# Performance work log

Hardware: AMD Instinct MI355X
Metric: run time of the kernel (lower is better)

## Reference

```python
import math
import jax, jax.numpy as jnp
from jax import lax

D_MODEL = 2048
BATCH = 4
SEQ = 4096
DEPTH = 2

GRID_W = 64
CTX_LEN = 256
ATTN_WIDTH = D_MODEL // 2
DA_HEAD_DIM = 128
DA_HEADS = ATTN_WIDTH // (2 * DA_HEAD_DIM)
SSM_WIDTH = D_MODEL // 4
SSM_GROUP = 16
SSM_GROUPS = SSM_WIDTH // SSM_GROUP
SSM_STATE = 64
FOURIER_WIDTH = D_MODEL - ATTN_WIDTH - SSM_WIDTH
FOURIER_HEADS = 4
FOURIER_GROUP = FOURIER_WIDTH // FOURIER_HEADS
MIX_WIDTH = ATTN_WIDTH + SSM_WIDTH + FOURIER_WIDTH
IN_WIDTH = 3 * ATTN_WIDTH + SSM_WIDTH + FOURIER_WIDTH
D_FF = -(-8 * D_MODEL // (3 * 256)) * 256
N_MOD = 6
Q_BLOCK = 128
ROPE_BASE = 10000.0
ROPE_PAIRS = DA_HEAD_DIM // 4
NORM_EPS = 1e-6
SUBLN_EPS = 1e-5
DT_MIN = 1e-3
DT_MAX = 1e-1
C_SCALE = 0.5


def rmsnorm(x, g, eps=NORM_EPS):
    xf = x.astype(jnp.float32)
    y = xf * lax.rsqrt(jnp.mean(xf * xf, axis=-1, keepdims=True) + eps)
    return (y * g.astype(jnp.float32)).astype(x.dtype)


def rope_tables(n_tokens):
    rows = n_tokens // GRID_W
    r = jnp.broadcast_to(jnp.arange(rows, dtype=jnp.float32)[:, None], (rows, GRID_W)).reshape(-1)
    col = jnp.broadcast_to(jnp.arange(GRID_W, dtype=jnp.float32)[None, :], (rows, GRID_W)).reshape(-1)
    inv = ROPE_BASE ** (-jnp.arange(ROPE_PAIRS, dtype=jnp.float32) / ROPE_PAIRS)
    ang = jnp.stack([r[:, None] * inv, col[:, None] * inv], axis=1)
    return jnp.cos(ang), jnp.sin(ang)


def apply_rope2d(x, cos, sin):
    b, t, h, m, d = x.shape
    xf = x.astype(jnp.float32).reshape(b, t, h, m, 2, 2, ROPE_PAIRS)
    x1, x2 = xf[..., 0, :], xf[..., 1, :]
    cs = cos[None, :, None, None]
    sn = sin[None, :, None, None]
    out = jnp.stack([x1 * cs - x2 * sn, x2 * cs + x1 * sn], axis=-2)
    return out.reshape(b, t, h, m, d).astype(x.dtype)


def diff_attend(q, k, v, lam):
    s = jnp.einsum('bqhcd,bkhcd->bhcqk', q, k).astype(jnp.float32) * (DA_HEAD_DIM ** -0.5)
    p = jax.nn.softmax(s, axis=-1)
    a = p[:, :, 0] - lam * p[:, :, 1]
    return jnp.einsum('bhqk,bkhe->bqhe', a.astype(v.dtype), v)


def diff_attention(q, k, v, qc, kc, vc, lam_q1, lam_k1, lam_q2, lam_k2, g_subln, lam_init, cos, sin, need_ctx):
    f32 = jnp.float32
    b, t = q.shape[:2]
    lam = (jnp.exp(jnp.sum(lam_q1.astype(f32) * lam_k1.astype(f32)))
           - jnp.exp(jnp.sum(lam_q2.astype(f32) * lam_k2.astype(f32))) + lam_init)
    q = apply_rope2d(q, cos, sin)
    k = apply_rope2d(k, cos, sin)
    k_all = jnp.concatenate([kc, k], axis=1)
    v_all = jnp.concatenate([vc, v], axis=1)
    nq = t // Q_BLOCK
    qb = q.reshape(b, nq, Q_BLOCK, DA_HEADS, 2, DA_HEAD_DIM).swapaxes(0, 1)
    o = lax.map(lambda blk: diff_attend(blk, k_all, v_all, lam), qb)
    o = o.swapaxes(0, 1).reshape(b, t, DA_HEADS, 2 * DA_HEAD_DIM)

    def finish(o_):
        return (rmsnorm(o_, g_subln, SUBLN_EPS) * (1.0 - lam_init)).reshape(o_.shape[0], o_.shape[1], ATTN_WIDTH)

    out = finish(o)
    out_c = finish(diff_attend(qc, kc, vc, lam)) if need_ctx else None
    return out, out_c


def _scan_combine(left, right):
    a1, b1 = left
    a2, b2 = right
    return a1 * a2, a2 * b1 + b2


def linear_recurrence(a_bar, bu, reverse):
    a_full = jnp.broadcast_to(a_bar, bu.shape)
    return lax.associative_scan(_scan_combine, (a_full, bu), reverse=reverse, axis=1)[1]


def s5_bidirectional(u, uc, a_re, a_im, log_dt, b_re, b_im, c_re, c_im, d_skip, w_glu, b_glu, need_ctx):
    f32 = jnp.float32
    bsz, t = u.shape[:2]
    ug = u.astype(f32).reshape(bsz, t, SSM_GROUPS, SSM_GROUP)
    ucg = uc.astype(f32).reshape(bsz, uc.shape[1], SSM_GROUPS, SSM_GROUP)
    dsk = d_skip.astype(f32).reshape(SSM_GROUPS, SSM_GROUP)
    y = dsk * ug
    yc = dsk * ucg if need_ctx else None
    u_cplx = ug.astype(jnp.complex64)
    uc_cplx = ucg.astype(jnp.complex64)
    for direction in range(2):
        rev = direction == 1
        lam_a = lax.complex(a_re[direction].astype(f32), a_im[direction].astype(f32))
        dt = jnp.exp(log_dt[direction].astype(f32))[:, None]
        a_bar = jnp.exp(lam_a * dt)
        b_bar = ((a_bar - 1.0) / lam_a)[:, :, None] * lax.complex(b_re[direction].astype(f32), b_im[direction].astype(f32))
        c_mat = lax.complex(c_re[direction].astype(f32), c_im[direction].astype(f32))
        h_ctx = linear_recurrence(a_bar, jnp.einsum('btgh,gph->btgp', uc_cplx, b_bar), rev)
        h0 = h_ctx[:, 0] if rev else h_ctx[:, -1]
        bu = jnp.einsum('btgh,gph->btgp', u_cplx, b_bar)
        edge = -1 if rev else 0
        bu = bu.at[:, edge].add(a_bar * h0)
        h = linear_recurrence(a_bar, bu, rev)
        y = y + jnp.real(jnp.einsum('btgp,ghp->btgh', h, c_mat))
        if need_ctx:
            yc = yc + jnp.real(jnp.einsum('btgp,ghp->btgh', h_ctx, c_mat))

    def glu(yy):
        g = jax.nn.gelu(yy.reshape(yy.shape[0], yy.shape[1], SSM_WIDTH))
        return g * jax.nn.sigmoid(g @ w_glu.astype(f32) + b_glu.astype(f32))

    out = glu(y).astype(u.dtype)
    out_c = glu(yc).astype(uc.dtype) if need_ctx else None
    return out, out_c


def fourier_mix(u, w_four, b_four):
    bsz, t = u.shape[:2]
    ug = u.astype(jnp.float32).reshape(bsz, t, FOURIER_HEADS, FOURIER_GROUP)
    mixed = jnp.real(jnp.fft.fft2(ug, axes=(1, 3), norm='ortho')).astype(u.dtype)
    out = jnp.einsum('btgc,gcd->btgd', mixed, w_four) + b_four
    return out.reshape(bsz, t, FOURIER_WIDTH)


def split_in(z):
    b, t = z.shape[:2]
    q = z[..., :ATTN_WIDTH].reshape(b, t, DA_HEADS, 2, DA_HEAD_DIM)
    k = z[..., ATTN_WIDTH:2 * ATTN_WIDTH].reshape(b, t, DA_HEADS, 2, DA_HEAD_DIM)
    v = z[..., 2 * ATTN_WIDTH:3 * ATTN_WIDTH].reshape(b, t, DA_HEADS, 2 * DA_HEAD_DIM)
    u_ssm = z[..., 3 * ATTN_WIDTH:3 * ATTN_WIDTH + SSM_WIDTH]
    u_four = z[..., 3 * ATTN_WIDTH + SSM_WIDTH:]
    return q, k, v, u_ssm, u_four


def swiglu(h, w_gate, w_up, w_down):
    return (jax.nn.silu(h @ w_gate) * (h @ w_up)) @ w_down


def setup_inputs(seed: int = 0) -> dict:
    key = jax.random.key(seed)
    ks = jax.random.split(key, 32)
    f32 = jnp.float32
    L, D, G, P, H = DEPTH, D_MODEL, SSM_GROUPS, SSM_STATE, SSM_GROUP

    def nrm(k, shape, scale):
        return jax.random.normal(k, shape, f32) * scale

    n_idx = jnp.arange(P, dtype=f32)
    return {
        'x': nrm(ks[0], (BATCH, SEQ, D), 1.0),
        'c': nrm(ks[1], (BATCH, D), 1.0),
        'ctx': nrm(ks[2], (BATCH, CTX_LEN, D), 1.0),
        'c_ctx': nrm(ks[3], (D,), 1.0),
        'w_mod': nrm(ks[4], (L, D, N_MOD * D), D ** -0.5),
        'b_mod': nrm(ks[5], (L, N_MOD * D), 0.01),
        'g_mix_pre': 1.0 + nrm(ks[6], (L, D), 0.02),
        'g_mix_post': 1.0 + nrm(ks[7], (L, D), 0.02),
        'g_ffn_pre': 1.0 + nrm(ks[8], (L, D), 0.02),
        'g_ffn_post': 1.0 + nrm(ks[9], (L, D), 0.02),
        'w_in': nrm(ks[10], (L, D, IN_WIDTH), D ** -0.5),
        'w_out': nrm(ks[11], (L, MIX_WIDTH, D), MIX_WIDTH ** -0.5),
        'lam_q1': nrm(ks[12], (L, DA_HEAD_DIM), 0.1),
        'lam_k1': nrm(ks[13], (L, DA_HEAD_DIM), 0.1),
        'lam_q2': nrm(ks[14], (L, DA_HEAD_DIM), 0.1),
        'lam_k2': nrm(ks[15], (L, DA_HEAD_DIM), 0.1),
        'g_subln': 1.0 + nrm(ks[16], (L, 2 * DA_HEAD_DIM), 0.02),
        'ssm_a_re': -0.5 + nrm(ks[17], (L, 2, G, P), 0.01),
        'ssm_a_im': math.pi * n_idx + nrm(ks[18], (L, 2, G, P), 0.01),
        'ssm_log_dt': jax.random.uniform(ks[19], (L, 2, G), f32, minval=math.log(DT_MIN), maxval=math.log(DT_MAX)),
        'ssm_b_re': nrm(ks[20], (L, 2, G, P, H), (2 * H) ** -0.5),
        'ssm_b_im': nrm(ks[21], (L, 2, G, P, H), (2 * H) ** -0.5),
        'ssm_c_re': nrm(ks[22], (L, 2, G, H, P), C_SCALE),
        'ssm_c_im': nrm(ks[23], (L, 2, G, H, P), C_SCALE),
        'ssm_d': nrm(ks[24], (L, SSM_WIDTH), 1.0),
        'w_glu': nrm(ks[25], (L, SSM_WIDTH, SSM_WIDTH), SSM_WIDTH ** -0.5),
        'b_glu': nrm(ks[26], (L, SSM_WIDTH), 0.01),
        'w_four': nrm(ks[27], (L, FOURIER_HEADS, FOURIER_GROUP, FOURIER_GROUP), FOURIER_GROUP ** -0.5),
        'b_four': nrm(ks[28], (L, FOURIER_HEADS, FOURIER_GROUP), 0.01),
        'w_gate': nrm(ks[29], (L, D, D_FF), D ** -0.5),
        'w_up': nrm(ks[30], (L, D, D_FF), D ** -0.5),
        'w_down': nrm(ks[31], (L, D_FF, D), D_FF ** -0.5),
    }


def reference(x, c, ctx, c_ctx, w_mod, b_mod, g_mix_pre, g_mix_post, g_ffn_pre, g_ffn_post, w_in, w_out,
              lam_q1, lam_k1, lam_q2, lam_k2, g_subln, ssm_a_re, ssm_a_im, ssm_log_dt, ssm_b_re, ssm_b_im,
              ssm_c_re, ssm_c_im, ssm_d, w_glu, b_glu, w_four, b_four, w_gate, w_up, w_down):
    n_tok = x.shape[1]
    cos, sin = rope_tables(n_tok)
    xl, xc = x, ctx
    for l in range(DEPTH):
        need_ctx = l < DEPTH - 1
        lam_init = 0.8 - 0.6 * math.exp(-0.3 * l)
        m = (jax.nn.silu(c) @ w_mod[l] + b_mod[l]).reshape(c.shape[0], 1, N_MOD, D_MODEL)
        mc = (jax.nn.silu(c_ctx) @ w_mod[l] + b_mod[l]).reshape(1, 1, N_MOD, D_MODEL)

        h = rmsnorm(xl, g_mix_pre[l]) * (1.0 + m[:, :, 1]) + m[:, :, 0]
        hc = rmsnorm(xc, g_mix_pre[l]) * (1.0 + mc[:, :, 1]) + mc[:, :, 0]
        q, k, v, u_ssm, u_four = split_in(h @ w_in[l])
        qc, kc, vc, uc_ssm, uc_four = split_in(hc @ w_in[l])
        att, att_c = diff_attention(q, k, v, qc, kc, vc, lam_q1[l], lam_k1[l], lam_q2[l], lam_k2[l],
                                    g_subln[l], lam_init, cos, sin, need_ctx)
        ssm, ssm_c = s5_bidirectional(u_ssm, uc_ssm, ssm_a_re[l], ssm_a_im[l], ssm_log_dt[l], ssm_b_re[l],
                                      ssm_b_im[l], ssm_c_re[l], ssm_c_im[l], ssm_d[l], w_glu[l], b_glu[l], need_ctx)
        four = fourier_mix(u_four, w_four[l], b_four[l])
        mix = jnp.concatenate([att, ssm, four], axis=-1) @ w_out[l]
        xl = xl + m[:, :, 2] * rmsnorm(mix, g_mix_post[l])

        f = swiglu(rmsnorm(xl, g_ffn_pre[l]) * (1.0 + m[:, :, 4]) + m[:, :, 3], w_gate[l], w_up[l], w_down[l])
        xl = xl + m[:, :, 5] * rmsnorm(f, g_ffn_post[l])

        if need_ctx:
            four_c = fourier_mix(uc_four, w_four[l], b_four[l])
            mix_c = jnp.concatenate([att_c, ssm_c, four_c], axis=-1) @ w_out[l]
            xc = xc + mc[:, :, 2] * rmsnorm(mix_c, g_mix_post[l])
            fc = swiglu(rmsnorm(xc, g_ffn_pre[l]) * (1.0 + mc[:, :, 4]) + mc[:, :, 3], w_gate[l], w_up[l], w_down[l])
            xc = xc + mc[:, :, 5] * rmsnorm(fc, g_ffn_post[l])
    return xl
```

## Files before the change

### kernel.hip

```cpp
#include <hip/hip_runtime.h>
#include <hip/hip_cooperative_groups.h>
#include <cstdio>
#include <cstdint>
namespace cg = cooperative_groups;

typedef unsigned short bf16_t;
using bf16x8 = __attribute__((ext_vector_type(8))) short;
using s16x4  = __attribute__((ext_vector_type(4))) short;
using f32x4  = __attribute__((ext_vector_type(4))) float;
using f32x16 = __attribute__((ext_vector_type(16))) float;
using u32x4  = __attribute__((ext_vector_type(4))) unsigned;
using u32x2  = __attribute__((ext_vector_type(2))) unsigned;
#define LAS __attribute__((address_space(3)))

constexpr int NB = 4, SEQ = 4096, CTXL = 256, TPB = SEQ + CTXL  , TT = NB * TPB  ;
constexpr int DM = 2048, NIN = 4608, DFF = 5632, NMODC = 6 * DM  ;
constexpr int NTHREADS = 512, SHM_BYTES = 131072;

constexpr size_t al256(size_t x) { return (x + 255) / 256 * 256; }
constexpr size_t OFF_X    = 0;
constexpr size_t OFF_WIN  = OFF_X + (size_t)TT * DM * 4;
constexpr size_t OFF_WOUT = OFF_WIN + (size_t)NIN * DM * 2;
constexpr size_t OFF_WGU  = OFF_WOUT + (size_t)DM * DM * 2;
constexpr size_t OFF_WD   = OFF_WGU + (size_t)2 * DFF * DM * 2;
constexpr size_t OFF_WGLU = OFF_WD + (size_t)DM * DFF * 2;
constexpr size_t OFF_DFTL = OFF_WGLU + (size_t)512 * 512 * 2;
constexpr size_t OFF_DFTC = OFF_DFTL + (size_t)2 * 4096 * 4096 * 2;
constexpr size_t OFF_MP   = OFF_DFTC + (size_t)2 * 256 * 256 * 2;
constexpr size_t OFF_MOD  = OFF_MP + (size_t)16 * 5 * 24576 * 4;
constexpr size_t OFF_ROPE = OFF_MOD + (size_t)2 * 5 * NMODC * 4;
constexpr size_t OFF_WCS  = OFF_ROPE + (size_t)2 * 64 * 32 * 4;
constexpr size_t OFF_PW   = OFF_WCS + (size_t)2 * 2 * 4 * 128 * 128 * 4;
constexpr size_t OFF_BB   = OFF_PW + (size_t)2 * 32 * 2 * 33 * 64 * 8;
constexpr size_t OFF_MK   = OFF_BB + (size_t)2 * 32 * 2 * 64 * 16 * 8;
constexpr size_t OFF_TF   = OFF_MK + (size_t)2 * 32 * 2 * 32 * 256 * 4;
constexpr size_t OFF_EM   = OFF_TF + (size_t)32 * 512 * 768 * 2;
constexpr size_t OFF_BAR  = OFF_EM + (size_t)32 * 256 * 512 * 2;
constexpr size_t OFF_HN   = OFF_BAR + 16384;
constexpr size_t OFF_Z1   = OFF_HN + (size_t)TT * DM * 2;
constexpr size_t Z1_Q = 0, Z1_K = (size_t)TT * 1024 * 2, Z1_V = 2 * Z1_K;
constexpr size_t OFF_Z2   = OFF_Z1 + (size_t)TT * DM * 4;
constexpr size_t Z2_FC = 0, Z2_FS = Z2_FC + (size_t)TT * 512 * 4;
constexpr size_t Z2_UG = Z2_FS + (size_t)TT * 512 * 4;
constexpr size_t Z2_SB = Z2_UG + (size_t)32 * 768 * 768 * 2;
constexpr size_t Z2_CAT = Z2_SB + (size_t)32 * 768 * 256 * 4;
constexpr size_t Z2_GG = Z2_CAT + (size_t)TT * DM * 2;
constexpr size_t Z2_END = Z2_GG + (size_t)TT * 512 * 2;
constexpr size_t Z2_SIZE = Z2_END > (size_t)TT * DFF * 2 ? Z2_END : (size_t)TT * DFF * 2;
constexpr size_t WS_NEED = OFF_Z2 + Z2_SIZE;
static_assert(WS_NEED <= (size_t)805306368, "workspace over 768 MiB");


struct Params {
  const float *x, *c, *ctx, *c_ctx, *w_mod, *b_mod, *g_mix_pre, *g_mix_post, *g_ffn_pre, *g_ffn_post, *w_in, *w_out;
  const float *lam_q1, *lam_k1, *lam_q2, *lam_k2, *g_subln, *ssm_a_re, *ssm_a_im, *ssm_log_dt, *ssm_b_re, *ssm_b_im;
  const float *ssm_c_re, *ssm_c_im, *ssm_d, *w_glu, *b_glu, *w_four, *b_four, *w_gate, *w_up, *w_down;
  float* out; char* ws;
};

__device__ __forceinline__ unsigned cvtpk(float lo, float hi) { unsigned r; asm volatile("v_cvt_pk_bf16_f32 %0, %1, %2" : "=v"(r) : "v"(lo), "v"(hi)); return r; }
__device__ __forceinline__ float bf2f(unsigned short b) { return __uint_as_float((unsigned)b << 16); }
__device__ __forceinline__ float wave_sum(float v) {
  v += __shfl_xor(v, 32); v += __shfl_xor(v, 16); v += __shfl_xor(v, 8); v += __shfl_xor(v, 4); v += __shfl_xor(v, 2); v += __shfl_xor(v, 1); return v;
}
__device__ __forceinline__ void my_sincos(float x, float& s, float& c) {
  const double xd = (double)x; const double kd = rint(xd * 0.63661977236758134); const double r = xd - kd * 1.5707963267948966;
  const double r2 = r * r;
  const double sn = r * (1.0 - r2 / 6.0 * (1.0 - r2 / 20.0 * (1.0 - r2 / 42.0 * (1.0 - r2 / 72.0 * (1.0 - r2 / 110.0 * (1.0 - r2 / 156.0))))));
  const double cs = 1.0 - r2 / 2.0 * (1.0 - r2 / 12.0 * (1.0 - r2 / 30.0 * (1.0 - r2 / 56.0 * (1.0 - r2 / 90.0 * (1.0 - r2 / 132.0)))));
  const int q = ((int)kd) & 3;
  const double ss = (q == 0) ? sn : (q == 1) ? cs : (q == 2) ? -sn : -cs;
  const double cc = (q == 0) ? cs : (q == 1) ? -sn : (q == 2) ? -cs : sn;
  s = (float)ss; c = (float)cc;
}
__device__ __forceinline__ float sigmoidf_(float x) { return 1.f / (1.f + __expf(-x)); }
__device__ __forceinline__ float gelu_tanh(float y) { const float u = 0.7978845608028654f * (y + 0.044715f * y * y * y); return y * sigmoidf_(2.f * u); }

namespace gm {
constexpr int BM = 256, BK = 64, HALF = 128, HTB = HALF * BK * 2, NXCD = 8, WGM = 8;
__device__ __forceinline__ int lds_byte(int r, int c) { const int st = (r >> 4) * 2 + (c >> 5), rr = r & 15, cc = c & 31, ob = rr * 64 + cc * 2; return st * 1024 + (ob ^ (((ob >> 9) & 1) << 5)); }
__device__ __forceinline__ void stage_rc(int b, int& R, int& C) { const int st = b / 1024, sb = b % 1024, swz = sb ^ (((sb >> 9) & 1) << 5); R = (st >> 1) * 16 + swz / 64; C = (st & 1) * 32 + (swz % 64) / 2; }
__device__ __forceinline__ void tile_of(int wgid, int nM, int nN, int& pm, int& pn) {
  const int nwg = nM * nN; { const int q = nwg / NXCD, r = nwg % NXCD, xcd = wgid % NXCD, off = wgid / NXCD; wgid = (xcd < r ? xcd * (q + 1) : r * (q + 1) + (xcd - r) * q) + off; }
  const int nig = WGM * nN, gid = wgid / nig, fm = gid * WGM, gsz = (nM - fm) < WGM ? (nM - fm) : WGM;
  pm = fm + ((wgid % nig) % gsz); pn = (wgid % nig) / gsz;
}
struct Unit { int pm, pn; };

template <bool SWAP, class Epi, class Sched>
__device__ __forceinline__ void gemm_phase(LAS unsigned char* lds, const int lda, const int ldb, const int K, const Sched& S, const Epi& E) {
  int tid_ = threadIdx.x; asm volatile("" : "+v"(tid_));
  const int tid = tid_, wid = __builtin_amdgcn_readfirstlane(tid >> 6), lane = tid & 63, wr = wid >> 2, wc = wid & 3, fr = lane & 15, fq = lane >> 4;
  const int nt = K / BK;
  unsigned voffA[2], voffB[2];
#pragma unroll
  for (int i = 0; i < 2; ++i) { int R, C; stage_rc(tid * 16 + i * 8192, R, C); voffA[i] = (unsigned)(R * lda + C) * 2u; voffB[i] = (unsigned)(R * ldb + C) * 2u; }
  const size_t kstep = (size_t)(BK * 2), hstepA = (size_t)HALF * lda * 2, hstepB = (size_t)HALF * ldb * 2;
  const unsigned ldsw = (unsigned)wid * 1024u;
  const int aoff = lds_byte(wr * 64 + fr, fq * 8), boff = lds_byte(wc * 32 + fr, fq * 8);
#define PG8_SA(b, h) (((b) * 2 + (h)) * HTB)
#define PG8_SB(b, h) ((4 + (b) * 2 + (h)) * HTB)
#define PG8_STAGE(bufoff, gbase, voff) do { _Pragma("unroll") for (int _i = 0; _i < 2; ++_i) \
    __builtin_amdgcn_global_load_lds((const unsigned*)((const char*)(gbase) + (voff)[_i]), (LAS unsigned*)(lds + (bufoff) + ldsw + _i * 8192), 16, 0, 0); } while (0)
#define PG8_LDA(dst, b, h) do { _Pragma("unroll") for (int m = 0; m < 4; ++m) _Pragma("unroll") for (int k = 0; k < 2; ++k) dst[m][k] = *(const LAS bf16x8*)(lds + PG8_SA(b, h) + aoff + m * 2048 + k * 1024); } while (0)
#define PG8_LDB(dst, b, h) do { _Pragma("unroll") for (int n = 0; n < 2; ++n) _Pragma("unroll") for (int k = 0; k < 2; ++k) dst[n][k] = *(const LAS bf16x8*)(lds + PG8_SB(b, h) + boff + n * 2048 + k * 1024); } while (0)
#define PG8_MMA(ai, bj, At, Bt) do { __builtin_amdgcn_s_setprio(1); _Pragma("unroll") for (int m = 0; m < 4; ++m) _Pragma("unroll") for (int n = 0; n < 2; ++n) _Pragma("unroll") for (int k = 0; k < 2; ++k) \
    acc[ai][bj][m][n] = SWAP ? __builtin_amdgcn_mfma_f32_16x16x32_bf16(Bt[n][k], At[m][k], acc[ai][bj][m][n], 0, 0, 0) \
                             : __builtin_amdgcn_mfma_f32_16x16x32_bf16(At[m][k], Bt[n][k], acc[ai][bj][m][n], 0, 0, 0); __builtin_amdgcn_s_setprio(0); } while (0)
#define PG8_WAIT_V(n) asm volatile("s_waitcnt vmcnt(" #n ")" ::: "memory")
#define PG8_WAIT_L(n) asm volatile("s_waitcnt lgkmcnt(" #n ")" ::: "memory")
#define PG8_BAR __builtin_amdgcn_s_barrier()
#define PG8_SCHED __builtin_amdgcn_sched_barrier(0)
  Unit cur, nxt; int ui = 0;
  if (!S.next(0, cur)) return;
  f32x4 acc[2][2][4][2];
#pragma unroll
// ... 324 lines not shown
      for (int k = 0; k < 128; ++k) { const f32x4 w = *(const f32x4*)(wp + (size_t)k * NMODC);
#pragma unroll
        for (int v = 0; v < 5; ++v) a[v] += w * lds[v * DM + ks * 128 + k]; }
#pragma unroll
      for (int v = 0; v < 5; ++v) *(f32x4*)(MP + ((size_t)ks * 5 + v) * 24576 + gc) = a[v];
    }
  }
  __syncthreads();
  {
    float* rc = (float*)(p.ws + OFF_ROPE); float* rs = rc + 64 * 32;
    for (long i = c.gtid; i < 64 * 32; i += c.nthr) { const int pos = (int)(i >> 5), pp = (int)(i & 31);
      const float inv = (float)exp2(-(double)pp / 32.0 * 13.287712379549449); float s, cc; my_sincos((float)pos * inv, s, cc); rc[i] = cc; rs[i] = s; }
  }
  {
    bf16_t* DL = (bf16_t*)(p.ws + OFF_DFTL);
    for (long i = c.gtid; i < 2L * 4096 * 512; i += c.nthr) { const int part = (int)(i >> 21), k = (int)((i >> 9) & 4095), t0 = (int)(i & 511) * 8; float v[8];
#pragma unroll
      for (int j = 0; j < 8; ++j) { const float ph = (float)((k * (t0 + j)) & 4095) * (1.f / 4096.f); v[j] = (part ? __builtin_amdgcn_sinf(ph) : __builtin_amdgcn_cosf(ph)) * (1.f / 64.f); }
      u32x4 w = {cvtpk(v[0], v[1]), cvtpk(v[2], v[3]), cvtpk(v[4], v[5]), cvtpk(v[6], v[7])}; *(u32x4*)(DL + i * 8) = w; }
    bf16_t* DC = (bf16_t*)(p.ws + OFF_DFTC);
    for (long i = c.gtid; i < 2L * 256 * 32; i += c.nthr) { const int part = (int)(i >> 13), k = (int)((i >> 5) & 255), t0 = (int)(i & 31) * 8; float v[8];
#pragma unroll
      for (int j = 0; j < 8; ++j) { const float ph = (float)((k * (t0 + j)) & 255) * (1.f / 256.f); v[j] = (part ? __builtin_amdgcn_sinf(ph) : __builtin_amdgcn_cosf(ph)) * (1.f / 16.f); }
      u32x4 w = {cvtpk(v[0], v[1]), cvtpk(v[2], v[3]), cvtpk(v[4], v[5]), cvtpk(v[6], v[7])}; *(u32x4*)(DC + i * 8) = w; }
  }
  {
    float* W = (float*)(p.ws + OFF_WCS);
    for (long i = c.gtid; i < 2L * 2 * 4 * 128 * 128; i += c.nthr) { const int d = (int)(i & 127), cc = (int)((i >> 7) & 127), g = (int)((i >> 14) & 3), cs = (int)((i >> 16) & 1), l = (int)(i >> 17);
      const float* wf = p.w_four + ((size_t)(l * 4 + g) * 128) * 128 + d; float a = 0.f;
      for (int j = 0; j < 128; ++j) { const float ph = (float)((j * cc) & 127) * (1.f / 128.f); a += (cs ? __builtin_amdgcn_sinf(ph) : __builtin_amdgcn_cosf(ph)) * wf[(size_t)j * 128]; }
      W[i] = a * 0.08838834764831845f; }
  }
}

__device__ __forceinline__ void reduce_mod(const Params& p, const Ctx& c) {
  const float* MP = (const float*)(p.ws + OFF_MP); float* MOD = (float*)(p.ws + OFF_MOD);
  for (long o = c.gtid; o < 5L * 24576; o += c.nthr) { const int v = (int)(o / 24576), gc = (int)(o % 24576), l = gc / NMODC, col = gc % NMODC;
    float a = p.b_mod[gc];
#pragma unroll
    for (int ks = 0; ks < 16; ++ks) a += MP[((size_t)ks * 5 + v) * 24576 + gc];
    MOD[(size_t)(l * 5 + v) * NMODC + col] = a; }
}

__device__ __forceinline__ void prenorm_row(const f32x4 (&x)[8], float rinv, const float* g, const float* sc, const float* sh, bf16_t* dst, int lane) {
#pragma unroll
  for (int i = 0; i < 8; ++i) { const int col = (lane + 64 * i) * 4; const f32x4 gg = *(const f32x4*)(g + col), s1 = *(const f32x4*)(sc + col), s0 = *(const f32x4*)(sh + col);
    const f32x4 y = (x[i] * rinv * gg) * (s1 + 1.f) + s0; u32x2 o = {cvtpk(y[0], y[1]), cvtpk(y[2], y[3])}; *(u32x2*)(dst + col) = o; }
}
__device__ __forceinline__ float sumsq8(const f32x4 (&x)[8]) { float s = 0.f;
#pragma unroll
  for (int i = 0; i < 8; ++i) s += x[i][0] * x[i][0] + x[i][1] * x[i][1] + x[i][2] * x[i][2] + x[i][3] * x[i][3];
  return wave_sum(s); }

__device__ __forceinline__ const float* xrow_src(const Params& p, int l, int b, int t, int row) {
  if (l != 0) return (const float*)(p.ws + OFF_X) + (size_t)row * DM;
  const float* base = t < CTXL ? p.ctx : p.x; const size_t off = t < CTXL ? ((size_t)b * CTXL + t) * DM : ((size_t)b * SEQ + (t - CTXL)) * DM; return base + off;
}
__device__ __forceinline__ void phase_prenorm(const Params& p, const Ctx& c, int l) {
  bf16_t* Hn = (bf16_t*)(p.ws + OFF_HN);
  for (int row = c.gwave; row < TT; row += c.nwave) { const int b = row / TPB, t = row % TPB, v = t < CTXL ? 4 : b;
    f32x4 x[8]; const f32x4* xr = (const f32x4*)xrow_src(p, l, b, t, row);
#pragma unroll
    for (int i = 0; i < 8; ++i) x[i] = xr[c.lane + 64 * i];
    const float rinv = rsqrtf(sumsq8(x) * (1.f / DM) + 1e-6f);
    prenorm_row(x, rinv, p.g_mix_pre + (size_t)l * DM, modp(p, l, v, 1), modp(p, l, v, 0), Hn + (size_t)row * DM, c.lane); }
}
__device__ __forceinline__ void phase_postmix(const Params& p, const Ctx& c, int l, bool last) {
  float* X = (float*)(p.ws + OFF_X); const bf16_t* MIX = (const bf16_t*)(p.ws + OFF_Z1); bf16_t* Hn = (bf16_t*)(p.ws + OFF_HN);
  for (int row = c.gwave; row < TT; row += c.nwave) { const int b = row / TPB, t = row % TPB, v = t < CTXL ? 4 : b; if (last && t < CTXL) continue;
    f32x4 m[8], x[8]; const u32x2* mr = (const u32x2*)(MIX + (size_t)row * DM); f32x4* xr = (f32x4*)(X + (size_t)row * DM); const f32x4* xs = (const f32x4*)xrow_src(p, l, b, t, row);
    if (t < CTXL) { const u32x2* sl = (const u32x2*)(p.ws + OFF_Z2) + ((size_t)b * CTXL + t) * (DM / 4);
#pragma unroll
      for (int i = 0; i < 8; ++i) { m[i] = (f32x4){0.f, 0.f, 0.f, 0.f}; x[i] = xs[c.lane + 64 * i]; }
      for (int s = 0; s < 8; ++s) {
#pragma unroll
        for (int i = 0; i < 8; ++i) { const u32x2 w = sl[(size_t)s * NB * CTXL * (DM / 4) + c.lane + 64 * i]; m[i] += (f32x4){__uint_as_float(w[0] << 16), __uint_as_float(w[0] & 0xffff0000u), __uint_as_float(w[1] << 16), __uint_as_float(w[1] & 0xffff0000u)}; } } }
    else {
#pragma unroll
    for (int i = 0; i < 8; ++i) { const u32x2 w = mr[c.lane + 64 * i]; m[i] = (f32x4){__uint_as_float(w[0] << 16), __uint_as_float(w[0] & 0xffff0000u), __uint_as_float(w[1] << 16), __uint_as_float(w[1] & 0xffff0000u)}; x[i] = xs[c.lane + 64 * i]; } }
    const float r1 = rsqrtf(sumsq8(m) * (1.f / DM) + 1e-6f); const float* gp = p.g_mix_post + (size_t)l * DM; const float* m2 = modp(p, l, v, 2);
#pragma unroll
    for (int i = 0; i < 8; ++i) { const int col = (c.lane + 64 * i) * 4; x[i] += *(const f32x4*)(m2 + col) * (m[i] * r1 * *(const f32x4*)(gp + col)); xr[c.lane + 64 * i] = x[i]; }
    const float r2 = rsqrtf(sumsq8(x) * (1.f / DM) + 1e-6f);
    prenorm_row(x, r2, p.g_ffn_pre + (size_t)l * DM, modp(p, l, v, 4), modp(p, l, v, 3), Hn + (size_t)row * DM, c.lane); }
}
__device__ __forceinline__ void phase_postffn(const Params& p, const Ctx& c, int l, bool last) {
  float* X = (float*)(p.ws + OFF_X); const bf16_t* F = (const bf16_t*)(p.ws + OFF_Z1 + (size_t)TT * DM * 2); bf16_t* Hn = (bf16_t*)(p.ws + OFF_HN);
  for (int row = c.gwave; row < TT; row += c.nwave) { const int b = row / TPB, t = row % TPB, v = t < CTXL ? 4 : b; if (last && t < CTXL) continue;
    f32x4 m[8], x[8]; const u32x2* mr = (const u32x2*)(F + (size_t)row * DM); f32x4* xr = (f32x4*)(X + (size_t)row * DM);
    if (t < CTXL) { const u32x2* sl = (const u32x2*)(p.ws + OFF_Z1) + ((size_t)b * CTXL + t) * (DM / 4);
#pragma unroll
      for (int i = 0; i < 8; ++i) { m[i] = (f32x4){0.f, 0.f, 0.f, 0.f}; x[i] = xr[c.lane + 64 * i]; }
      for (int s = 0; s < 11; ++s) {
#pragma unroll
        for (int i = 0; i < 8; ++i) { const u32x2 w = sl[(size_t)s * NB * CTXL * (DM / 4) + c.lane + 64 * i]; m[i] += (f32x4){__uint_as_float(w[0] << 16), __uint_as_float(w[0] & 0xffff0000u), __uint_as_float(w[1] << 16), __uint_as_float(w[1] & 0xffff0000u)}; } } }
    else {
#pragma unroll
    for (int i = 0; i < 8; ++i) { const u32x2 w = mr[c.lane + 64 * i]; m[i] = (f32x4){__uint_as_float(w[0] << 16), __uint_as_float(w[0] & 0xffff0000u), __uint_as_float(w[1] << 16), __uint_as_float(w[1] & 0xffff0000u)}; x[i] = xr[c.lane + 64 * i]; } }
    const float r1 = rsqrtf(sumsq8(m) * (1.f / DM) + 1e-6f); const float* gp = p.g_ffn_post + (size_t)l * DM; const float* m5 = modp(p, l, v, 5);
#pragma unroll
    for (int i = 0; i < 8; ++i) { const int col = (c.lane + 64 * i) * 4; x[i] += *(const f32x4*)(m5 + col) * (m[i] * r1 * *(const f32x4*)(gp + col)); }
    if (last) { f32x4* o = (f32x4*)(p.out + ((size_t)b * SEQ + (t - CTXL)) * DM);
#pragma unroll
      for (int i = 0; i < 8; ++i) o[c.lane + 64 * i] = x[i]; }
    else {
#pragma unroll
      for (int i = 0; i < 8; ++i) xr[c.lane + 64 * i] = x[i];
      const float r2 = rsqrtf(sumsq8(x) * (1.f / DM) + 1e-6f);
      prenorm_row(x, r2, p.g_mix_pre + (size_t)(l + 1) * DM, modp(p, l + 1, v, 1), modp(p, l + 1, v, 0), Hn + (size_t)row * DM, c.lane); } }
}

typedef f32x4 Acc[2][2][4][2];
__device__ __forceinline__ int lat_pm(int i) { return (i >> 4) * 17 + 1 + (i & 15); }

struct SchedMN {
  const char* A; const char* B; size_t strA, strB;
  int nM, nN, pn0, latonly, nextra, blk, nblk;
  __device__ __forceinline__ bool next(int i, gm::Unit& u) const {
    const int it = i * nblk + blk, nmain = nM * nN;
    if (it < nmain) { gm::tile_of(it, nM, nN, u.pm, u.pn); if (latonly) u.pm = lat_pm(u.pm); u.pn += pn0; return true; }
    if (it < nmain + nextra) { const int j = it - nmain; u.pm = (j / 10) * 17; u.pn = 4 + (j % 10); return true; }
    return false;
  }
  __device__ __forceinline__ const char* pA(const gm::Unit& u) const { return A + (size_t)u.pm * strA; }
  __device__ __forceinline__ const char* pB(const gm::Unit& u) const { return B + (size_t)u.pn * strB; }
};

struct EpiIn {
  bf16_t *Qb, *Kb, *Vb, *UG, *PT; const float *rc, *rs;
  __device__ __forceinline__ void operator()(const Acc& acc, const gm::Unit& u, int wr, int wc, int fr, int fq) const {
    const int pm = u.pm, pn = u.pn; const bool isctx = (pm % 17) == 0; const int brow = pm * 256;
#pragma unroll
    for (int ai = 0; ai < 2; ++ai)
#pragma unroll
      for (int m = 0; m < 4; ++m) { const int row = brow + ai * 128 + wr * 64 + m * 16 + fr;
        if (pn < 8) { bf16_t* dst = Qb + (size_t)(pn >> 2) * TT * 1024 + (size_t)row * 1024 + (pn & 3) * 256 + wc * 32 + fq * 4;
          f32x4 cs = {1.f, 1.f, 1.f, 1.f}, sn = {0.f, 0.f, 0.f, 0.f};
          if (!isctx) { const int tl = (row % TPB) - CTXL; const int pos = (wc >> 1) ? (tl & 63) : (tl >> 6); const int p0 = (wc & 1) * 16 + fq * 4;
            cs = *(const f32x4*)(rc + pos * 32 + p0); sn = *(const f32x4*)(rs + pos * 32 + p0); }
#pragma unroll
          for (int bj = 0; bj < 2; ++bj) { const f32x4 v1 = acc[ai][bj][m][0], v2 = acc[ai][bj][m][1]; const f32x4 o1 = v1 * cs - v2 * sn, o2 = v2 * cs + v1 * sn;
            u32x2 w1 = {cvtpk(o1[0], o1[1]), cvtpk(o1[2], o1[3])}, w2 = {cvtpk(o2[0], o2[1]), cvtpk(o2[2], o2[3])};
            *(u32x2*)(dst + bj * 128) = w1; *(u32x2*)(dst + bj * 128 + 16) = w2; } }
        else if (pn < 12) { bf16_t* dst = Vb + (size_t)row * 1024 + (pn - 8) * 256 + wc * 32 + fq * 4;
#pragma unroll
          for (int bj = 0; bj < 2; ++bj)
#pragma unroll
            for (int n = 0; n < 2; ++n) { const f32x4 v = acc[ai][bj][m][n]; u32x2 w = {cvtpk(v[0], v[1]), cvtpk(v[2], v[3])}; *(u32x2*)(dst + bj * 128 + n * 16) = w; } }
        else if (pn < 14) { const int b = row / TPB, t = row % TPB; bf16_t* dst = UG + ((size_t)(b * 136 + (t >> 5))) * 768 + (t & 31) * 16 + ((fq * 4) & 15);
#pragma unroll
          for (int bj = 0; bj < 2; ++bj)
#pragma unroll
            for (int n = 0; n < 2; ++n) { const int g = ((pn - 12) * 256 + bj * 128 + wc * 32 + n * 16 + fq * 4) >> 4; const f32x4 v = acc[ai][bj][m][n];
              u32x2 w = {cvtpk(v[0], v[1]), cvtpk(v[2], v[3])}; *(u32x2*)(dst + (size_t)g * 768 * 768) = w; } }
        else {
          const int b = pm / 17, tt = pm % 17, part = (pn - 14) >> 1; const size_t cb = (size_t)(part * NB + b) * 512 + (pn & 1) * 256; const size_t ld = tt == 0 ? 256 : 4096;
          bf16_t* dstm = PT + (tt == 0 ? (size_t)2 * NB * 512 * 4096 + cb * 256 : cb * 4096 + (size_t)(tt - 1) * 256) + ai * 128 + wr * 64 + m * 16 + fr;
#pragma unroll
          for (int bj = 0; bj < 2; ++bj)
#pragma unroll
// ... 227 lines not shown
  if (threadIdx.x == 0) (void)xb_add(&bar[XB_XCNT(b.x)], 1u);
  return b;
}
__device__ __forceinline__ void xcd_barrier_complete(unsigned* bar, unsigned x, unsigned& nloc, unsigned& nx) {
  const unsigned G = gridDim.x * gridDim.y * gridDim.z;
  unsigned sum, cnt, mine, sp = 0u;
  for (;;) {
    sum = 0u; cnt = 0u; mine = 0u;
#pragma unroll
    for (unsigned j = 0; j < 16; ++j) { const unsigned c = xb_ld(&bar[XB_XCNT(j)]); sum += c; cnt += (c > 0u) ? 1u : 0u; mine = (j == x) ? c : mine; }
    if (sum == G) break;
    __builtin_amdgcn_s_sleep(1);
    if ((++sp & 255u) == 0u) { if (xb_ld(&bar[XB_TMO])) break; if (sp > XB_SPIN_CAP) { atomicAdd(&bar[XB_TMO], 1u); break; } }
  }
  nloc = mine > 0u ? mine : 1u; nx = cnt > 0u ? cnt : 1u;
}
__device__ __forceinline__ void xcd_barrier(const XcdBarrier& b) {
  asm volatile("s_waitcnt vmcnt(0)" ::: "memory");
  __syncthreads();
  if (threadIdx.x == 0) {
    unsigned* bar = b.bar;
    __builtin_amdgcn_s_waitcnt(0);
    unsigned nloc = b.st[0], nx = b.st[1];
    if (nloc == 0u) { xcd_barrier_complete(bar, b.x, nloc, nx); b.st[0] = nloc; b.st[1] = nx; }
    const unsigned old = xb_add(&bar[XB_XSUB(b.x)], 1u);
    const unsigned gen = old / nloc;
    if (old + 1u == (gen + 1u) * nloc) {
      __builtin_amdgcn_fence(__ATOMIC_RELEASE, "agent");
      asm volatile("s_waitcnt vmcnt(0)" ::: "memory");
      const unsigned og = xb_add(&bar[XB_TOP], 1u);
      const unsigned tg = og / nx;
      if (og + 1u == (tg + 1u) * nx) xb_add(&bar[XB_TOPGEN], 1u);
      else XB_SPIN(xb_ld(&bar[XB_TOPGEN]) == tg, bar);
      __builtin_amdgcn_fence(__ATOMIC_ACQUIRE, "agent");
      xb_add(&bar[XB_XGEN(b.x)], 1u);
      asm volatile("s_waitcnt vmcnt(0)" ::: "memory");
    } else {
      XB_SPIN(xb_ld(&bar[XB_XGEN(b.x)]) == gen, bar);
      __builtin_amdgcn_fence(__ATOMIC_ACQUIRE, "agent");
      asm volatile("s_waitcnt vmcnt(0)" ::: "memory");
    }
  }
  __syncthreads();
}

__global__ void __launch_bounds__(NTHREADS) mega(Params p_arg) {
  extern __shared__ __attribute__((aligned(16))) char shm[];
  __shared__ uint4 xb_words;
  cg::grid_group grid = cg::this_grid();
  typedef const __attribute__((address_space(4))) Params* KP;
  KP kp = (KP)__builtin_amdgcn_kernarg_segment_ptr();
  unsigned* bar = (unsigned*)(p_arg.ws + OFF_BAR);
  if (threadIdx.x == 0) xb_words = make_uint4(0u, 0u, 0u, 0u);
  if (blockIdx.x == 0) for (int i = threadIdx.x; i < XCD_BAR_WORDS; i += NTHREADS) bar[i] = 0u;
  __syncthreads();
  Ctx c;
#define RECTX() do { asm volatile("" : "+s"(kp)); int t_ = threadIdx.x; asm volatile("" : "+v"(t_)); int b_ = blockIdx.x; asm volatile("" : "+s"(b_)); \
    c.tid = t_; c.wid = t_ >> 6; c.lane = t_ & 63; c.blk = b_; c.nblk = gridDim.x; c.gwave = c.blk * 8 + c.wid; c.nwave = c.nblk * 8; \
    c.gtid = (long)c.blk * NTHREADS + c.tid; c.nthr = (long)c.nblk * NTHREADS; } while (0)
  RECTX();
  LAS unsigned char* gshm = (LAS unsigned char*)shm; float* fl = (float*)shm;

#define PP (*(const Params*)kp)
#define GSYNC() do { RECTX(); XcdBarrier xb_; xb_.bar = (unsigned*)(kp->ws + OFF_BAR); xb_.x = xb_xcc_id(); xb_.st = (volatile LAS unsigned*)&xb_words; xcd_barrier(xb_); } while (0)
  phase0a(PP, c, fl);
  RECTX(); ssm_tables(PP, c);
  RECTX(); convert_weights(PP, c, 0, fl);
  grid.sync();
  RECTX(); if (threadIdx.x == 0) (void)xb_add((unsigned*)(kp->ws + OFF_BAR) + XB_XCNT(xb_xcc_id()), 1u);
  RECTX(); reduce_mod(PP, c);
  RECTX(); fold_four(PP, c, 0, fl);
  RECTX(); ssm_build_mef(PP, c, 0);
  GSYNC();
  RECTX(); ssm_build_t(PP, c, 0);
  RECTX(); phase_prenorm(PP, c, 0);
  GSYNC();
  for (int l = 0; l < 2; ++l) {
    const bool last = (l == 1);
    RECTX(); phase_gemm_in(PP, c, l, gshm);
    GSYNC();
    RECTX(); phase_fourier(PP, c, l, gshm);
    RECTX(); phase_ssm_states(PP, c, gshm);
    GSYNC();
    RECTX(); ssm_carry(PP, c, l);
    RECTX(); phase_attn(PP, c, l, shm);
    GSYNC();
    RECTX(); phase_ssm_y(PP, c, last, gshm);
    RECTX(); phase_combine(PP, c, l, last);
    GSYNC();
    RECTX(); phase_glu(PP, c, l, last, gshm);
    GSYNC();
    RECTX(); phase_gemm_f32out<DM, 8>(PP, c, last, kp->ws + OFF_Z2 + Z2_CAT, kp->ws + OFF_WOUT, kp->ws + OFF_Z1, kp->ws + OFF_Z2, gshm);
    GSYNC();
    if (!last) { RECTX(); ssm_build_mef(PP, c, 1); }
    RECTX(); phase_postmix(PP, c, l, last);
    GSYNC();
    RECTX(); phase_gemm_gu(PP, c, last, gshm);
    GSYNC();
    RECTX(); phase_gemm_f32out<DFF, 11>(PP, c, last, kp->ws + OFF_Z2, kp->ws + OFF_WD, kp->ws + OFF_Z1 + (size_t)TT * DM * 2, kp->ws + OFF_Z1, gshm);
    GSYNC();
    if (!last) { RECTX(); ssm_build_t(PP, c, 1); }
    RECTX(); phase_postffn(PP, c, l, last);
    if (!last) { RECTX(); convert_weights(PP, c, 1, fl); RECTX(); fold_four(PP, c, 1, fl); GSYNC(); }
  }
}

extern "C" void kernel_launch(void* const* d_in, const int* in_sizes, int n_in, void* d_out, int out_size, void* d_ws, size_t ws_size,
                              hipStream_t stream) {
  static int grid_blocks = 0;
  if (!grid_blocks) {
    (void)hipFuncSetAttribute((const void*)mega, hipFuncAttributeMaxDynamicSharedMemorySize, SHM_BYTES);
    int dev = 0, cus = 0, per_cu = 0;
    (void)hipGetDevice(&dev);
    (void)hipDeviceGetAttribute(&cus, hipDeviceAttributeMultiprocessorCount, dev);
    (void)hipOccupancyMaxActiveBlocksPerMultiprocessor(&per_cu, mega, NTHREADS, SHM_BYTES);
    if (per_cu < 1) per_cu = 1;
    grid_blocks = cus;
  }
  if (n_in != 32 || ws_size < WS_NEED) { fprintf(stderr, "kernel_launch: bad n_in %d or ws %zu < %zu\n", n_in, ws_size, WS_NEED); return; }
  Params p{};
  const float** f = (const float**)&p;
  for (int i = 0; i < 32; ++i) f[i] = (const float*)d_in[i];
  p.out = (float*)d_out; p.ws = (char*)d_ws;
  void* args[] = {&p};
  hipError_t e = hipLaunchCooperativeKernel((void*)mega, dim3(grid_blocks), dim3(NTHREADS), args, SHM_BYTES, stream);
  if (e != hipSuccess) fprintf(stderr, "cooperative launch failed: %s (grid %d)\n", hipGetErrorString(e), grid_blocks);
}
```

Measured before the change: 5.352 ms.

## Store residual stream in fp16, use DPP wave reduction, replace first grid sync

The fp32 residual buffer X is now held in fp16 workspace, which halves the bytes read and written by the post-mix and post-FFN row phases. Layer 0 still reads the fp32 inputs directly. The wave sum now uses DPP row ops plus readlanes instead of xor shuffles. The barrier counters are cleared by a host memset before launch, so the first cooperative grid.sync can become the custom XCD barrier. The fp16 residual loses precision and range compared with fp32, and the barrier reset now depends on the memset running first.

```diff
diff --git a/kernel.hip b/kernel.hip
--- a/kernel.hip
+++ b/kernel.hip
@@ -19,7 +19,7 @@
 
 constexpr size_t al256(size_t x) { return (x + 255) / 256 * 256; }
 constexpr size_t OFF_X    = 0;
-constexpr size_t OFF_WIN  = OFF_X + (size_t)TT * DM * 4;
+constexpr size_t OFF_WIN  = OFF_X + (size_t)TT * DM * 2;
 constexpr size_t OFF_WOUT = OFF_WIN + (size_t)NIN * DM * 2;
 constexpr size_t OFF_WGU  = OFF_WOUT + (size_t)DM * DM * 2;
 constexpr size_t OFF_WD   = OFF_WGU + (size_t)2 * DFF * DM * 2;
@@ -60,8 +60,11 @@
 
 __device__ __forceinline__ unsigned cvtpk(float lo, float hi) { unsigned r; asm volatile("v_cvt_pk_bf16_f32 %0, %1, %2" : "=v"(r) : "v"(lo), "v"(hi)); return r; }
 __device__ __forceinline__ float bf2f(unsigned short b) { return __uint_as_float((unsigned)b << 16); }
+template <int CTRL> __device__ __forceinline__ float dpp_add(float v) { return v + __uint_as_float(__builtin_amdgcn_update_dpp(0u, __float_as_uint(v), CTRL, 0xf, 0xf, false)); }
 __device__ __forceinline__ float wave_sum(float v) {
-  v += __shfl_xor(v, 32); v += __shfl_xor(v, 16); v += __shfl_xor(v, 8); v += __shfl_xor(v, 4); v += __shfl_xor(v, 2); v += __shfl_xor(v, 1); return v;
+  v = dpp_add<0xB1>(v); v = dpp_add<0x4E>(v); v = dpp_add<0x141>(v); v = dpp_add<0x140>(v);
+  const int vi = (int)__float_as_uint(v);
+  return (__uint_as_float((unsigned)__builtin_amdgcn_readlane(vi, 0)) + __uint_as_float((unsigned)__builtin_amdgcn_readlane(vi, 16))) + (__uint_as_float((unsigned)__builtin_amdgcn_readlane(vi, 32)) + __uint_as_float((unsigned)__builtin_amdgcn_readlane(vi, 48)));
 }
 __device__ __forceinline__ void my_sincos(float x, float& s, float& c) {
   const double xd = (double)x; const double kd = rint(xd * 0.63661977236758134); const double r = xd - kd * 1.5707963267948966;
@@ -492,8 +495,10 @@
   for (int i = 0; i < 8; ++i) s += x[i][0] * x[i][0] + x[i][1] * x[i][1] + x[i][2] * x[i][2] + x[i][3] * x[i][3];
   return wave_sum(s); }
 
+typedef _Float16 h16x4 __attribute__((ext_vector_type(4)));
+__device__ __forceinline__ f32x4 ldx(const _Float16* p) { const h16x4 h = *(const h16x4*)p; return __builtin_convertvector(h, f32x4); }
+__device__ __forceinline__ void stx(_Float16* p, f32x4 v) { *(h16x4*)p = __builtin_convertvector(v, h16x4); }
 __device__ __forceinline__ const float* xrow_src(const Params& p, int l, int b, int t, int row) {
-  if (l != 0) return (const float*)(p.ws + OFF_X) + (size_t)row * DM;
   const float* base = t < CTXL ? p.ctx : p.x; const size_t off = t < CTXL ? ((size_t)b * CTXL + t) * DM : ((size_t)b * SEQ + (t - CTXL)) * DM; return base + off;
 }
 __device__ __forceinline__ void phase_prenorm(const Params& p, const Ctx& c, int l) {
@@ -506,9 +511,9 @@
     prenorm_row(x, rinv, p.g_mix_pre + (size_t)l * DM, modp(p, l, v, 1), modp(p, l, v, 0), Hn + (size_t)row * DM, c.lane); }
 }
 __device__ __forceinline__ void phase_postmix(const Params& p, const Ctx& c, int l, bool last) {
-  float* X = (float*)(p.ws + OFF_X); const bf16_t* MIX = (const bf16_t*)(p.ws + OFF_Z1); bf16_t* Hn = (bf16_t*)(p.ws + OFF_HN);
+  _Float16* X = (_Float16*)(p.ws + OFF_X); const bf16_t* MIX = (const bf16_t*)(p.ws + OFF_Z1); bf16_t* Hn = (bf16_t*)(p.ws + OFF_HN);
   for (int row = c.gwave; row < TT; row += c.nwave) { const int b = row / TPB, t = row % TPB, v = t < CTXL ? 4 : b; if (last && t < CTXL) continue;
-    f32x4 m[8], x[8]; const u32x2* mr = (const u32x2*)(MIX + (size_t)row * DM); f32x4* xr = (f32x4*)(X + (size_t)row * DM); const f32x4* xs = (const f32x4*)xrow_src(p, l, b, t, row);
+    f32x4 m[8], x[8]; const u32x2* mr = (const u32x2*)(MIX + (size_t)row * DM); _Float16* xr = X + (size_t)row * DM; const f32x4* xs = (const f32x4*)xrow_src(p, 0, b, t, row);
     if (t < CTXL) { const u32x2* sl = (const u32x2*)(p.ws + OFF_Z2) + ((size_t)b * CTXL + t) * (DM / 4);
 #pragma unroll
       for (int i = 0; i < 8; ++i) { m[i] = (f32x4){0.f, 0.f, 0.f, 0.f}; x[i] = xs[c.lane + 64 * i]; }
@@ -517,26 +522,26 @@
         for (int i = 0; i < 8; ++i) { const u32x2 w = sl[(size_t)s * NB * CTXL * (DM / 4) + c.lane + 64 * i]; m[i] += (f32x4){__uint_as_float(w[0] << 16), __uint_as_float(w[0] & 0xffff0000u), __uint_as_float(w[1] << 16), __uint_as_float(w[1] & 0xffff0000u)}; } } }
     else {
 #pragma unroll
-    for (int i = 0; i < 8; ++i) { const u32x2 w = mr[c.lane + 64 * i]; m[i] = (f32x4){__uint_as_float(w[0] << 16), __uint_as_float(w[0] & 0xffff0000u), __uint_as_float(w[1] << 16), __uint_as_float(w[1] & 0xffff0000u)}; x[i] = xs[c.lane + 64 * i]; } }
+    for (int i = 0; i < 8; ++i) { const u32x2 w = mr[c.lane + 64 * i]; m[i] = (f32x4){__uint_as_float(w[0] << 16), __uint_as_float(w[0] & 0xffff0000u), __uint_as_float(w[1] << 16), __uint_as_float(w[1] & 0xffff0000u)}; x[i] = (l == 0) ? xs[c.lane + 64 * i] : ldx(xr + (c.lane + 64 * i) * 4); } }
     const float r1 = rsqrtf(sumsq8(m) * (1.f / DM) + 1e-6f); const float* gp = p.g_mix_post + (size_t)l * DM; const float* m2 = modp(p, l, v, 2);
 #pragma unroll
-    for (int i = 0; i < 8; ++i) { const int col = (c.lane + 64 * i) * 4; x[i] += *(const f32x4*)(m2 + col) * (m[i] * r1 * *(const f32x4*)(gp + col)); xr[c.lane + 64 * i] = x[i]; }
+    for (int i = 0; i < 8; ++i) { const int col = (c.lane + 64 * i) * 4; x[i] += *(const f32x4*)(m2 + col) * (m[i] * r1 * *(const f32x4*)(gp + col)); stx(xr + col, x[i]); }
     const float r2 = rsqrtf(sumsq8(x) * (1.f / DM) + 1e-6f);
     prenorm_row(x, r2, p.g_ffn_pre + (size_t)l * DM, modp(p, l, v, 4), modp(p, l, v, 3), Hn + (size_t)row * DM, c.lane); }
 }
 __device__ __forceinline__ void phase_postffn(const Params& p, const Ctx& c, int l, bool last) {
-  float* X = (float*)(p.ws + OFF_X); const bf16_t* F = (const bf16_t*)(p.ws + OFF_Z1 + (size_t)TT * DM * 2); bf16_t* Hn = (bf16_t*)(p.ws + OFF_HN);
+  _Float16* X = (_Float16*)(p.ws + OFF_X); const bf16_t* F = (const bf16_t*)(p.ws + OFF_Z1 + (size_t)TT * DM * 2); bf16_t* Hn = (bf16_t*)(p.ws + OFF_HN);
   for (int row = c.gwave; row < TT; row += c.nwave) { const int b = row / TPB, t = row % TPB, v = t < CTXL ? 4 : b; if (last && t < CTXL) continue;
-    f32x4 m[8], x[8]; const u32x2* mr = (const u32x2*)(F + (size_t)row * DM); f32x4* xr = (f32x4*)(X + (size_t)row * DM);
+    f32x4 m[8], x[8]; const u32x2* mr = (const u32x2*)(F + (size_t)row * DM); _Float16* xr = X + (size_t)row * DM;
     if (t < CTXL) { const u32x2* sl = (const u32x2*)(p.ws + OFF_Z1) + ((size_t)b * CTXL + t) * (DM / 4);
 #pragma unroll
-      for (int i = 0; i < 8; ++i) { m[i] = (f32x4){0.f, 0.f, 0.f, 0.f}; x[i] = xr[c.lane + 64 * i]; }
+      for (int i = 0; i < 8; ++i) { m[i] = (f32x4){0.f, 0.f, 0.f, 0.f}; x[i] = ldx(xr + (c.lane + 64 * i) * 4); }
       for (int s = 0; s < 11; ++s) {
 #pragma unroll
         for (int i = 0; i < 8; ++i) { const u32x2 w = sl[(size_t)s * NB * CTXL * (DM / 4) + c.lane + 64 * i]; m[i] += (f32x4){__uint_as_float(w[0] << 16), __uint_as_float(w[0] & 0xffff0000u), __uint_as_float(w[1] << 16), __uint_as_float(w[1] & 0xffff0000u)}; } } }
     else {
 #pragma unroll
-    for (int i = 0; i < 8; ++i) { const u32x2 w = mr[c.lane + 64 * i]; m[i] = (f32x4){__uint_as_float(w[0] << 16), __uint_as_float(w[0] & 0xffff0000u), __uint_as_float(w[1] << 16), __uint_as_float(w[1] & 0xffff0000u)}; x[i] = xr[c.lane + 64 * i]; } }
+    for (int i = 0; i < 8; ++i) { const u32x2 w = mr[c.lane + 64 * i]; m[i] = (f32x4){__uint_as_float(w[0] << 16), __uint_as_float(w[0] & 0xffff0000u), __uint_as_float(w[1] << 16), __uint_as_float(w[1] & 0xffff0000u)}; x[i] = ldx(xr + (c.lane + 64 * i) * 4); } }
     const float r1 = rsqrtf(sumsq8(m) * (1.f / DM) + 1e-6f); const float* gp = p.g_ffn_post + (size_t)l * DM; const float* m5 = modp(p, l, v, 5);
 #pragma unroll
     for (int i = 0; i < 8; ++i) { const int col = (c.lane + 64 * i) * 4; x[i] += *(const f32x4*)(m5 + col) * (m[i] * r1 * *(const f32x4*)(gp + col)); }
@@ -545,7 +550,7 @@
       for (int i = 0; i < 8; ++i) o[c.lane + 64 * i] = x[i]; }
     else {
 #pragma unroll
-      for (int i = 0; i < 8; ++i) xr[c.lane + 64 * i] = x[i];
+      for (int i = 0; i < 8; ++i) stx(xr + (c.lane + 64 * i) * 4, x[i]);
       const float r2 = rsqrtf(sumsq8(x) * (1.f / DM) + 1e-6f);
       prenorm_row(x, r2, p.g_mix_pre + (size_t)(l + 1) * DM, modp(p, l + 1, v, 1), modp(p, l + 1, v, 0), Hn + (size_t)row * DM, c.lane); } }
 }
@@ -879,7 +884,8 @@
   KP kp = (KP)__builtin_amdgcn_kernarg_segment_ptr();
   unsigned* bar = (unsigned*)(p_arg.ws + OFF_BAR);
   if (threadIdx.x == 0) xb_words = make_uint4(0u, 0u, 0u, 0u);
-  if (blockIdx.x == 0) for (int i = threadIdx.x; i < XCD_BAR_WORDS; i += NTHREADS) bar[i] = 0u;
+  if (p_arg.out == nullptr) grid.sync();
+  if (threadIdx.x == 0) (void)xb_add(bar + XB_XCNT(xb_xcc_id()), 1u);
   __syncthreads();
   Ctx c;
 #define RECTX() do { asm volatile("" : "+s"(kp)); int t_ = threadIdx.x; asm volatile("" : "+v"(t_)); int b_ = blockIdx.x; asm volatile("" : "+s"(b_)); \
@@ -893,8 +899,7 @@
   phase0a(PP, c, fl);
   RECTX(); ssm_tables(PP, c);
   RECTX(); convert_weights(PP, c, 0, fl);
-  grid.sync();
-  RECTX(); if (threadIdx.x == 0) (void)xb_add((unsigned*)(kp->ws + OFF_BAR) + XB_XCNT(xb_xcc_id()), 1u);
+  GSYNC();
   RECTX(); reduce_mod(PP, c);
   RECTX(); fold_four(PP, c, 0, fl);
   RECTX(); ssm_build_mef(PP, c, 0);
@@ -949,6 +954,7 @@
   const float** f = (const float**)&p;
   for (int i = 0; i < 32; ++i) f[i] = (const float*)d_in[i];
   p.out = (float*)d_out; p.ws = (char*)d_ws;
+  (void)hipMemsetAsync((char*)d_ws + OFF_BAR, 0, 16384, stream);
   void* args[] = {&p};
   hipError_t e = hipLaunchCooperativeKernel((void*)mega, dim3(grid_blocks), dim3(NTHREADS), args, SHM_BYTES, stream);
   if (e != hipSuccess) fprintf(stderr, "cooperative launch failed: %s (grid %d)\n", hipGetErrorString(e), grid_blocks);
```

New measurement: 5.306 ms. Within noise of the previous version (-0.8%).
